# Kernel tuning notes

Measured on AMD Instinct MI355X. Metric: run time of the kernel, lower is better.

## Reference

```python
"""Hybrid diffusion / flow-matching backbone step: parallel head groups per layer
(GQA attention with qk-RMSNorm and 2-D axial rotary | short gated conv | multi-scale
pooling), each branch SiLU-gated (Mamba-block style), one combined input projection,
one output projection, adaLN shift/scale/gate modulation, context as an un-noised prefix.

Inputs:
  x_prompt (BATCH, SEQ, D_MODEL)            context tokens of new requests (group i)
  x_sample (DEC_BATCH, DEC_SEQ, D_MODEL)    noisy latent grid tokens (group ii)
  cache_k  (DEC_BATCH, DEPTH, PAST_LEN, N_KV_HEADS, HEAD_DIM)  cached context keys (qk-normed, no rotary)
  cache_v  (DEC_BATCH, DEPTH, PAST_LEN, N_KV_HEADS, HEAD_DIM)  cached context values
  c        (DEC_BATCH, D_MODEL)             conditioning vector of latent requests
  c_ctx    (D_MODEL,)                       learned constant conditioning of context tokens
  weights (stacked over DEPTH)
Output tuple:
  (y_prompt (BATCH, SEQ, D_MODEL),
   y_sample (DEC_BATCH, DEC_SEQ, D_MODEL),
   new_k    (BATCH, DEPTH, SEQ, N_KV_HEADS, HEAD_DIM),
   new_v    (BATCH, DEPTH, SEQ, N_KV_HEADS, HEAD_DIM))
"""
import jax, jax.numpy as jnp
from jax import lax
import numpy as np

D_MODEL = 1024
BATCH = 16
SEQ = 256
DEPTH = 2
DEC_BATCH = 4
DEC_SEQ = 2048
PAST_LEN = 256

GRID_W = 64
N_HEADS = 8
N_KV_HEADS = 2
HEAD_DIM = D_MODEL // 16
ATTN_W = N_HEADS * HEAD_DIM
KV_W = N_KV_HEADS * HEAD_DIM
CONV_W = D_MODEL // 4
POOL_W = D_MODEL // 4
POOL_WINDOWS = (2, 4, 8, 16)
POOL_GROUP = POOL_W // len(POOL_WINDOWS)
MIX_W = ATTN_W + CONV_W + POOL_W
SPLIT_SIZES = (ATTN_W, KV_W, KV_W, ATTN_W, CONV_W, CONV_W, CONV_W, CONV_W, POOL_W, POOL_W)
IN_W = sum(SPLIT_SIZES)
SPLIT_IDX = [int(i) for i in np.cumsum(SPLIT_SIZES)[:-1]]
CONV_K = 3
ROPE_THETA = 10000.0
Q_BLOCK = 128
EPS = 1e-6


def _rmsnorm(x, g):
    xf = x.astype(jnp.float32)
    y = xf * lax.rsqrt(jnp.mean(xf * xf, axis=-1, keepdims=True) + EPS)
    return (y * g.astype(jnp.float32)).astype(x.dtype)


def _rope_angles(n):
    rows = n // GRID_W
    row = jnp.repeat(jnp.arange(rows), GRID_W).astype(jnp.float32)
    col = jnp.tile(jnp.arange(GRID_W), rows).astype(jnp.float32)
    half = HEAD_DIM // 2
    inv = 1.0 / (ROPE_THETA ** (jnp.arange(0, half, 2, dtype=jnp.float32) / half))
    return row[:, None] * inv, col[:, None] * inv


def _rot(x, ang):
    xf = x.astype(jnp.float32)
    x1, x2 = jnp.split(xf, 2, axis=-1)
    cs = jnp.cos(ang)[None, :, None, :]
    sn = jnp.sin(ang)[None, :, None, :]
    return jnp.concatenate([x1 * cs - x2 * sn, x2 * cs + x1 * sn], axis=-1).astype(x.dtype)


def _apply_rope(x, angs):
    half = HEAD_DIM // 2
    return jnp.concatenate([_rot(x[..., :half], angs[0]), _rot(x[..., half:], angs[1])], axis=-1)


def _attend(q, k, v):
    B, S, H, D = q.shape
    KV = k.shape[2]
    G = H // KV
    nb = S // Q_BLOCK
    qb = q.reshape(B, nb, Q_BLOCK, KV, G, D).transpose(1, 0, 2, 3, 4, 5)
    scale = HEAD_DIM ** -0.5

    def one(qblk):
        s = jnp.einsum('bqkgd,btkd->bkgqt', qblk, k).astype(jnp.float32) * scale
        p = jax.nn.softmax(s, axis=-1)
        return jnp.einsum('bkgqt,btkd->bqkgd', p.astype(v.dtype), v)

    o = lax.map(one, qb)
    return o.transpose(1, 0, 2, 3, 4, 5).reshape(B, S, H * D)


def _short_conv(x, w, b):
    n = x.shape[1]
    xp = jnp.pad(x, ((0, 0), (1, 1), (0, 0)))
    return xp[:, 0:n] * w[0] + xp[:, 1:n + 1] * w[1] + xp[:, 2:n + 2] * w[2] + b


def _pool_mix(u, w_pool, scale):
    n = u.shape[1]
    uf = u.astype(jnp.float32)
    cs = jnp.concatenate([jnp.zeros_like(uf[:, :1]), jnp.cumsum(uf, axis=1)], axis=1)
    t = jnp.arange(n)
    outs = []
    for gi, win in enumerate(POOL_WINDOWS):
        sl = slice(gi * POOL_GROUP, (gi + 1) * POOL_GROUP)
        lo = jnp.clip(t - win // 2, 0, n - 1)
        hi = jnp.clip(t - win // 2 + win - 1, 0, n - 1)
        cnt = (hi - lo + 1).astype(jnp.float32)
        d = (cs[:, hi + 1, sl] - cs[:, lo, sl]) / cnt[None, :, None] - uf[:, :, sl]
        outs.append(jnp.einsum('bnc,cd->bnd', d.astype(u.dtype), w_pool[gi]))
    return jnp.concatenate(outs, axis=-1) * scale


def _layer(x, mod, norm_g, w_in, q_g, k_g, conv_w, conv_b, pool_w, pool_scale, w_out,
           angs, ctx_k, ctx_v):
    B, n, _ = x.shape
    shift, scl, gate = jnp.split(mod, 3, axis=-1)
    xn = _rmsnorm(x, norm_g) * (1 + scl) + shift
    proj = xn @ w_in
    q, k, v, z_a, h_c, b_c, c_c, z_c, u_p, z_p = jnp.split(proj, SPLIT_IDX, axis=-1)
    q = _rmsnorm(q.reshape(B, n, N_HEADS, HEAD_DIM), q_g)
    k = _rmsnorm(k.reshape(B, n, N_KV_HEADS, HEAD_DIM), k_g)
    v = v.reshape(B, n, N_KV_HEADS, HEAD_DIM)
    if angs is None:
        k_all, v_all = k, v
    else:
        q = _apply_rope(q, angs)
        k_all = jnp.concatenate([_apply_rope(k, angs), ctx_k], axis=1)
        v_all = jnp.concatenate([v, ctx_v], axis=1)
    attn = _attend(q, k_all, v_all) * jax.nn.silu(z_a)
    conv = b_c * _short_conv(c_c * h_c, conv_w, conv_b) * jax.nn.silu(z_c)
    pool = _pool_mix(u_p, pool_w, pool_scale) * jax.nn.silu(z_p)
    out = jnp.concatenate([attn, conv, pool], axis=-1) @ w_out
    return x + gate * out, k, v


def setup_inputs(seed: int = 0) -> dict:
    key = jax.random.key(seed)
    ks = jax.random.split(key, 20)
    f32 = jnp.float32
    nrm = lambda k, shape, s: jax.random.normal(k, shape, f32) * s
    return {
        "x_prompt": nrm(ks[0], (BATCH, SEQ, D_MODEL), 1.0),
        "x_sample": nrm(ks[1], (DEC_BATCH, DEC_SEQ, D_MODEL), 1.0),
        "cache_k": nrm(ks[2], (DEC_BATCH, DEPTH, PAST_LEN, N_KV_HEADS, HEAD_DIM), 1.0),
        "cache_v": nrm(ks[3], (DEC_BATCH, DEPTH, PAST_LEN, N_KV_HEADS, HEAD_DIM), 1.0),
        "c": nrm(ks[4], (DEC_BATCH, D_MODEL), 1.0),
        "c_ctx": nrm(ks[5], (D_MODEL,), 1.0),
        "norm_g": 1.0 + nrm(ks[6], (DEPTH, D_MODEL), 0.05),
        "w_ada": nrm(ks[7], (DEPTH, D_MODEL, 3 * D_MODEL), 0.5 * D_MODEL ** -0.5),
        "b_ada": nrm(ks[8], (DEPTH, 3 * D_MODEL), 0.02),
        "w_in": nrm(ks[9], (DEPTH, D_MODEL, IN_W), D_MODEL ** -0.5),
        "q_norm_g": 1.0 + nrm(ks[10], (DEPTH, HEAD_DIM), 0.05),
        "k_norm_g": 1.0 + nrm(ks[11], (DEPTH, HEAD_DIM), 0.05),
        "conv_w": nrm(ks[12], (DEPTH, CONV_K, CONV_W), CONV_K ** -0.5),
        "conv_b": nrm(ks[13], (DEPTH, CONV_W), 0.02),
        "pool_w": nrm(ks[14], (DEPTH, len(POOL_WINDOWS), POOL_GROUP, POOL_GROUP), POOL_GROUP ** -0.5),
        "pool_scale": 1.0 + nrm(ks[15], (DEPTH, POOL_W), 0.1),
        "w_out": nrm(ks[16], (DEPTH, MIX_W, D_MODEL), MIX_W ** -0.5),
        "final_g": 1.0 + nrm(ks[17], (D_MODEL,), 0.05),
    }


def reference(x_prompt, x_sample, cache_k, cache_v, c, c_ctx, norm_g, w_ada, b_ada, w_in,
              q_norm_g, k_norm_g, conv_w, conv_b, pool_w, pool_scale, w_out, final_g):
    h = x_prompt
    new_ks, new_vs = [], []
    for l in range(DEPTH):
        mod = (jax.nn.silu(c_ctx) @ w_ada[l] + b_ada[l])[None, None, :]
        h, k_l, v_l = _layer(h, mod, norm_g[l], w_in[l], q_norm_g[l], k_norm_g[l], conv_w[l],
                             conv_b[l], pool_w[l], pool_scale[l], w_out[l], None, None, None)
        new_ks.append(k_l)
        new_vs.append(v_l)
    y_prompt = _rmsnorm(h, final_g)
    new_k = jnp.stack(new_ks, axis=1)
    new_v = jnp.stack(new_vs, axis=1)

    angs = _rope_angles(x_sample.shape[1])
    z = x_sample
    for l in range(DEPTH):
        mod = (jax.nn.silu(c) @ w_ada[l] + b_ada[l])[:, None, :]
        z, _, _ = _layer(z, mod, norm_g[l], w_in[l], q_norm_g[l], k_norm_g[l], conv_w[l],
                         conv_b[l], pool_w[l], pool_scale[l], w_out[l], angs,
                         cache_k[:, l], cache_v[:, l])
    y_sample = _rmsnorm(z, final_g)
    return (y_prompt, y_sample, new_k, new_v)
```

## Files before the change

### kernel.hip

```cpp
#include <hip/hip_runtime.h>
#include <hip/hip_cooperative_groups.h>
#include <cstdint>
#include <cstdio>
namespace cg = cooperative_groups;

#define LAS __attribute__((address_space(3)))
typedef unsigned short bf16_t;
typedef short bf16x8 __attribute__((ext_vector_type(8)));
typedef short s16x4 __attribute__((ext_vector_type(4)));
typedef float f32x4 __attribute__((ext_vector_type(4)));
typedef float f32x16 __attribute__((ext_vector_type(16)));
typedef unsigned u32x4 __attribute__((ext_vector_type(4)));
typedef unsigned u32x2 __attribute__((ext_vector_type(2)));

constexpr int NTOK = 12288, NCTX = 4096, DM = 1024, INW = 2816;
constexpr size_t OUT_NK = 12582912, OUT_NV = 13631488;
constexpr float EPSF = 1e-6f;
constexpr float QSCALE = 0.125f * 1.4426950408889634f;

struct Params {
    const float *x_prompt, *x_sample, *cache_k, *cache_v, *c, *c_ctx, *norm_g, *w_ada, *b_ada, *w_in, *q_g, *k_g, *conv_w, *conv_b,
        *pool_w, *pool_scale, *w_out, *final_g;
    float* out;
    unsigned* bar;
// ... 48 lines not shown
    } while (0)

struct XcdBarrier {
    unsigned* bar;
    unsigned x;
    volatile LAS unsigned* st;
};

__device__ __forceinline__ XcdBarrier xcd_barrier_post(unsigned* bar, volatile LAS unsigned* st) {
    XcdBarrier b;
    b.bar = bar;
    b.x = xb_xcc_id();
    b.st = st;
    if (threadIdx.x == 0) (void)xb_add(&bar[XB_XCNT(b.x)], 1u);
    return b;
}
__device__ __forceinline__ void xcd_barrier_complete(unsigned* bar, unsigned x, unsigned& nloc, unsigned& nx) {
    const unsigned G = gridDim.x * gridDim.y * gridDim.z;
    unsigned sum, cnt, mine, sp = 0u;
    for (;;) {
        sum = 0u; cnt = 0u; mine = 0u;
#pragma unroll
        for (unsigned j = 0; j < 16; ++j) {
            const unsigned c = xb_ld(&bar[XB_XCNT(j)]);
            sum += c; cnt += (c > 0u) ? 1u : 0u; mine = (j == x) ? c : mine;
        }
        if (sum == G) break;
        __builtin_amdgcn_s_sleep(1);
        if ((++sp & 255u) == 0u) {
            if (xb_ld(&bar[XB_TMO])) break;
            if (sp > XB_SPIN_CAP) { atomicAdd(&bar[XB_TMO], 1u); break; }
        }
    }
    nloc = mine > 0u ? mine : 1u;
    nx = cnt > 0u ? cnt : 1u;
}
__device__ __forceinline__ void xcd_barrier(const XcdBarrier& b) {
    asm volatile("s_waitcnt vmcnt(0)" ::: "memory");
    __syncthreads();
    if (threadIdx.x == 0) {
        unsigned* bar = b.bar;
        __builtin_amdgcn_s_waitcnt(0);
        unsigned nloc = b.st[0], nx = b.st[1];
        if (nloc == 0u) { xcd_barrier_complete(bar, b.x, nloc, nx); b.st[0] = nloc; b.st[1] = nx; }
        const unsigned old = xb_add(&bar[XB_XSUB(b.x)], 1u);
        const unsigned gen = old / nloc;
        if (old + 1u == (gen + 1u) * nloc) {
            __builtin_amdgcn_fence(__ATOMIC_RELEASE, "agent");
            asm volatile("s_waitcnt vmcnt(0)" ::: "memory");
            const unsigned og = xb_add(&bar[XB_TOP], 1u);
            const unsigned tg = og / nx;
            if (og + 1u == (tg + 1u) * nx) xb_add(&bar[XB_TOPGEN], 1u);
            else XB_SPIN(xb_ld(&bar[XB_TOPGEN]) == tg, bar);
            __builtin_amdgcn_fence(__ATOMIC_ACQUIRE, "agent");
            xb_add(&bar[XB_XGEN(b.x)], 1u);
            asm volatile("s_waitcnt vmcnt(0)" ::: "memory");
        } else {
            XB_SPIN(xb_ld(&bar[XB_XGEN(b.x)]) == gen, bar);
            __builtin_amdgcn_fence(__ATOMIC_ACQUIRE, "agent");
            asm volatile("s_waitcnt vmcnt(0)" ::: "memory");
        }
    }
    __syncthreads();
}

__device__ __forceinline__ void prep_mod_item(const Params& p, int item, unsigned char* smem) {
    const int tid = otid();
    float* sc = (float*)smem;
    float* red = (float*)(smem + 20480);
    const int l = item / 96, j0 = (item % 96) * 32;
    for (int idx = tid; idx < 5120; idx += 256) {
        const int v = idx >> 10, k = idx & 1023;
        const float cv = (v == 0) ? p.c_ctx[k] : p.c[(v - 1) * 1024 + k];
        sc[idx] = cv / (1.0f + expf(-cv));
    }
    __syncthreads();
    const int cgp = tid & 7, kg = tid >> 3;
    float acc[5][4];
#pragma unroll
    for (int v = 0; v < 5; ++v)
#pragma unroll
        for (int e = 0; e < 4; ++e) acc[v][e] = 0.f;
    const float* wp = p.w_ada + (size_t)l * 1024 * 3072 + j0 + cgp * 4;
#pragma unroll 8
    for (int kk = 0; kk < 32; ++kk) {
        const int k = kk * 32 + kg;
        const f32x4 w = *(const f32x4*)(wp + (size_t)k * 3072);
#pragma unroll
        for (int v = 0; v < 5; ++v) {
            const float s = sc[v * 1024 + k];
#pragma unroll
            for (int e = 0; e < 4; ++e) acc[v][e] += s * w[e];
        }
    }
#pragma unroll
    for (int v = 0; v < 5; ++v)
#pragma unroll
        for (int e = 0; e < 4; ++e) red[kg * 160 + v * 32 + cgp * 4 + e] = acc[v][e];
    __syncthreads();
    if (tid < 160) {
        float s = 0.f;
        for (int g = 0; g < 32; ++g) s += red[g * 160 + tid];
        const int v = tid >> 5, cc = tid & 31;
        p.modv[(size_t)(l * 5 + v) * 3072 + j0 + cc] = s + p.b_ada[l * 3072 + j0 + cc];
    }
    __syncthreads();
}

__device__ __forceinline__ void prep_transpose_tile(const float* src, bf16_t* dst, int N, int k0, int n0, unsigned char* smem) {
    const int tid = otid();
    bf16_t* T = (bf16_t*)smem;
    {
        const int row = tid >> 2, seg = tid & 3;
        const float* s = src + (size_t)(k0 + row) * N + n0 + seg * 16;
        f32x4 v[4];
#pragma unroll
        for (int i = 0; i < 4; ++i) v[i] = *(const f32x4*)(s + i * 4);
#pragma unroll
        for (int i = 0; i < 4; ++i)
#pragma unroll
            for (int e = 0; e < 4; ++e) {
                const unsigned u = pk_bf16(v[i][e], 0.f);
                T[(seg * 16 + i * 4 + e) * 72 + row] = (bf16_t)(u & 0xffffu);
            }
    }
    __syncthreads();
    {
        const int n = tid >> 2, seg = tid & 3;
        const u32x4 a = *(const u32x4*)(T + n * 72 + seg * 16);
        const u32x4 b = *(const u32x4*)(T + n * 72 + seg * 16 + 8);
        bf16_t* d = dst + (size_t)(n0 + n) * 1024 + k0 + seg * 16;
        *(u32x4*)d = a;
        *(u32x4*)(d + 8) = b;
    }
    __syncthreads();
}

__device__ __forceinline__ void phase_prep(const Params& p, unsigned char* smem) {
    const int NMOD = 192, NTI = 2 * 16 * 44, NTO = 2 * 16 * 16;
    for (int it = blockIdx.x; it < NMOD + NTI + NTO; it += gridDim.x) {
        if (it < NMOD) {
            prep_mod_item(p, it, smem);
        } else if (it < NMOD + NTI) {
            const int t = it - NMOD, l = t / 704, r = t % 704, kt = r / 44, nt = r % 44;
            prep_transpose_tile(p.w_in + (size_t)l * 1024 * INW, p.WinT + (size_t)l * INW * 1024, INW, kt * 64, nt * 64, smem);
        } else {
            const int t = it - NMOD - NTI, l = t / 256, r = t % 256, kt = r / 16, nt = r % 16;
            prep_transpose_tile(p.w_out + (size_t)l * 1024 * 1024, p.WoutT + (size_t)l * 1024 * 1024, 1024, kt * 64, nt * 64, smem);
        }
    }
    const int gsz = gridDim.x * 256;
    for (int i = blockIdx.x * 256 + otid(); i < 558080; i += gsz) {
        if (i < 524288) {
            const int which = i >> 18, j = i & 262143;
            const int d = j & 63, t = (j >> 6) & 255, kvh = (j >> 14) & 1, bl = j >> 15;
            const size_t si = ((size_t)(bl * 256 + t) * 2 + kvh) * 64 + d;
            const float v = which ? p.cache_v[si] : p.cache_k[si];
            (which ? p.vc : p.kc)[j] = (bf16_t)(pk_bf16(v, 0.f) & 0xffffu);
        } else if (i < 524288 + 32768) {
            const int j = i - 524288;
            const int cc = j & 63, d = (j >> 6) & 63, lg = j >> 12;
            const float v = p.pool_w[((size_t)lg * 64 + cc) * 64 + d];
            p.PoolT[j] = (bf16_t)(pk_bf16(v, 0.f) & 0xffffu);
        } else {
            const int j = i - 524288 - 32768;
            const int a = j & 15, r = j >> 4;
            const float inv = 1.0f / powf(10000.0f, (float)(2 * a) / 32.0f);
            const float ang = (float)r * inv;
            const float kf = rintf(ang * 0.15915494309189535f);
            float rr = fmaf(-kf, 6.2831854820251465f, ang);
            rr = fmaf(-kf, -1.7484555e-7f, rr);
            p.rope[j] = cosf(rr);
            p.rope[1024 + j] = sinf(rr);
        }
    }
}

__device__ __forceinline__ float wave_sum(float v) {
#pragma unroll
    for (int o = 32; o >= 1; o >>= 1) v += __shfl_xor(v, o);
    return v;
}

__device__ __forceinline__ void phase_xn(const Params& p, int layer) {
    const int tid = otid(), lane = tid & 63, wave = tid >> 6;
    for (int tok = blockIdx.x * 4 + wave; tok < NTOK; tok += gridDim.x * 4) {
        const float* src = layer == 0 ? (tok < NCTX ? p.x_prompt + (size_t)tok * DM : p.x_sample + (size_t)(tok - NCTX) * DM) : p.h + (size_t)tok * DM;
        const int v = tok < NCTX ? 0 : 1 + ((tok - NCTX) >> 11);
        const float* mv = p.modv + (size_t)(layer * 5 + v) * 3072;
        f32x4 x[4];
        float ss = 0.f;
#pragma unroll
        for (int i = 0; i < 4; ++i) {
            x[i] = *(const f32x4*)(src + i * 256 + lane * 4);
            ss += x[i][0] * x[i][0] + x[i][1] * x[i][1] + x[i][2] * x[i][2] + x[i][3] * x[i][3];
        }
        ss = wave_sum(ss);
        const float rstd = rsqrtf(ss * (1.0f / 1024.0f) + EPSF);
#pragma unroll
        for (int i = 0; i < 4; ++i) {
            const int k = i * 256 + lane * 4;
            const f32x4 g = *(const f32x4*)(p.norm_g + layer * 1024 + k);
            const f32x4 sh = *(const f32x4*)(mv + k);
            const f32x4 sc = *(const f32x4*)(mv + 1024 + k);
            float o[4];
#pragma unroll
            for (int e = 0; e < 4; ++e) o[e] = x[i][e] * rstd * g[e] * (1.0f + sc[e]) + sh[e];
            u32x2 w;
            w.x = pk_bf16(o[0], o[1]);
            w.y = pk_bf16(o[2], o[3]);
            *(u32x2*)(p.xn + (size_t)tok * DM + k) = w;
        }
    }
}

__device__ __forceinline__ void phase_final(const Params& p) {
    const int tid = otid(), lane = tid & 63, wave = tid >> 6;
    for (int tok = blockIdx.x * 4 + wave; tok < NTOK; tok += gridDim.x * 4) {
        float* row = p.out + (size_t)tok * DM;
        f32x4 x[4];
        float ss = 0.f;
#pragma unroll
        for (int i = 0; i < 4; ++i) {
            x[i] = *(const f32x4*)(row + i * 256 + lane * 4);
            ss += x[i][0] * x[i][0] + x[i][1] * x[i][1] + x[i][2] * x[i][2] + x[i][3] * x[i][3];
        }
        ss = wave_sum(ss);
        const float rstd = rsqrtf(ss * (1.0f / 1024.0f) + EPSF);
#pragma unroll
        for (int i = 0; i < 4; ++i) {
            const int k = i * 256 + lane * 4;
            const f32x4 g = *(const f32x4*)(p.final_g + k);
            f32x4 o;
#pragma unroll
            for (int e = 0; e < 4; ++e) o[e] = x[i][e] * rstd * g[e];
            *(f32x4*)(row + k) = o;
        }
    }
}

template <int MODE, int MI>
__device__ __forceinline__ void gemm_epilogue(const Params& p, int layer, int mw, int nw, f32x4 (&acc)[MI][4], int fr, int fq) {
    if (MODE == 0) {
        const bool ctx = mw < NCTX;
        if (nw < 640) {
            const bool isq = nw < 512;
            const float* gp = (isq ? p.q_g : p.k_g) + layer * 64;
            f32x4 gv[4];
#pragma unroll
            for (int ni = 0; ni < 4; ++ni) gv[ni] = *(const f32x4*)(gp + ni * 16 + fq * 4);
#pragma unroll
            for (int mi = 0; mi < MI; ++mi) {
                const int tok = mw + mi * 16 + fr;
                float ss = 0.f;
#pragma unroll
                for (int ni = 0; ni < 4; ++ni)
#pragma unroll
                    for (int e = 0; e < 4; ++e) ss += acc[mi][ni][e] * acc[mi][ni][e];
                ss += __shfl_xor(ss, 16);
                ss += __shfl_xor(ss, 32);
                const float rstd = rsqrtf(ss * (1.0f / 64.0f) + EPSF);
                f32x4 val[4];
#pragma unroll
                for (int ni = 0; ni < 4; ++ni) val[ni] = acc[mi][ni] * rstd * gv[ni];
                if (!isq && ctx) {
                    float* nk = p.out + OUT_NK + ((size_t)((tok >> 8) * 2 + layer) * 256 + (tok & 255)) * 128 + (nw - 512) + fq * 4;
#pragma unroll
                    for (int ni = 0; ni < 4; ++ni) *(f32x4*)(nk + ni * 16) = val[ni];
                }
                if (!ctx) {
                    const int pos = (tok - NCTX) & 2047, prow = pos >> 6, pcol = pos & 63;
                    const f32x4 cr = *(const f32x4*)(p.rope + prow * 16 + fq * 4), sr = *(const f32x4*)(p.rope + 1024 + prow * 16 + fq * 4);
                    const f32x4 cc = *(const f32x4*)(p.rope + pcol * 16 + fq * 4), sn = *(const f32x4*)(p.rope + 1024 + pcol * 16 + fq * 4);
                    const f32x4 a0 = val[0], a1 = val[1], a2 = val[2], a3 = val[3];
                    val[0] = a0 * cr - a1 * sr;
                    val[1] = a1 * cr + a0 * sr;
                    val[2] = a2 * cc - a3 * sn;
                    val[3] = a3 * cc + a2 * sn;
                }
                if (isq) {
#pragma unroll
                    for (int ni = 0; ni < 4; ++ni) val[ni] = val[ni] * QSCALE;
                }
                bf16_t* pr = p.proj + (size_t)tok * INW + nw + fq * 4;
#pragma unroll
                for (int ni = 0; ni < 4; ++ni) {
                    u32x2 w;
                    w.x = pk_bf16(val[ni][0], val[ni][1]);
                    w.y = pk_bf16(val[ni][2], val[ni][3]);
                    *(u32x2*)(pr + ni * 16) = w;
                }
            }
        } else {
            const bool isv = nw < 768;
#pragma unroll
            for (int mi = 0; mi < MI; ++mi) {
                const int tok = mw + mi * 16 + fr;
                bf16_t* pr = p.proj + (size_t)tok * INW + nw + fq * 4;
#pragma unroll
                for (int ni = 0; ni < 4; ++ni) {
                    u32x2 w;
                    w.x = pk_bf16(acc[mi][ni][0], acc[mi][ni][1]);
                    w.y = pk_bf16(acc[mi][ni][2], acc[mi][ni][3]);
                    *(u32x2*)(pr + ni * 16) = w;
                }
                if (isv && ctx) {
                    float* nv = p.out + OUT_NV + ((size_t)((tok >> 8) * 2 + layer) * 256 + (tok & 255)) * 128 + (nw - 640) + fq * 4;
#pragma unroll
                    for (int ni = 0; ni < 4; ++ni) *(f32x4*)(nv + ni * 16) = acc[mi][ni];
                }
            }
        }
    } else {
        const int v = mw < NCTX ? 0 : 1 + ((mw - NCTX) >> 11);
        const float* gate = p.modv + (size_t)(layer * 5 + v) * 3072 + 2048 + nw + fq * 4;
        f32x4 gt[4];
#pragma unroll
        for (int ni = 0; ni < 4; ++ni) gt[ni] = *(const f32x4*)(gate + ni * 16);
#pragma unroll
        for (int mi = 0; mi < MI; ++mi) {
            const int tok = mw + mi * 16 + fr;
            const float* ho = (layer == 0 ? (tok < NCTX ? p.x_prompt + (size_t)tok * DM : p.x_sample + (size_t)(tok - NCTX) * DM) : p.h + (size_t)tok * DM) + nw + fq * 4;
            float* hn = (layer == 0 ? p.h : p.out) + (size_t)tok * DM + nw + fq * 4;
#pragma unroll
            for (int ni = 0; ni < 4; ++ni) {
                const f32x4 o = *(const f32x4*)(ho + ni * 16);
                *(f32x4*)(hn + ni * 16) = o + gt[ni] * acc[mi][ni];
            }
        }
    }
}

template <int MODE>
__device__ __forceinline__ void gemm_tile(const Params& p, int layer, int mt, int nt, unsigned char* smem) {
    const int tid = otid(), lane = tid & 63, wave = tid >> 6, wm = wave >> 1, wn = wave & 1;
    const int fr = lane & 15, fq = lane >> 4;
    const int m0 = mt * 128, n0 = nt * 128;
    const bf16_t* A = (MODE == 0 ? p.xn : p.mix) + (size_t)m0 * 1024;
    const bf16_t* B = (MODE == 0 ? p.WinT + (size_t)layer * INW * 1024 : p.WoutT + (size_t)layer * 1024 * 1024) + (size_t)n0 * 1024;
    f32x4 acc[4][4];
#pragma unroll
    for (int i = 0; i < 4; ++i)
#pragma unroll
        for (int j = 0; j < 4; ++j) acc[i][j] = (f32x4){0.f, 0.f, 0.f, 0.f};

    const int srow = tid >> 3, scc = tid & 7;
    const bf16_t* ag = A + (size_t)srow * 1024 + scc * 8;
    const bf16_t* bg = B + (size_t)srow * 1024 + scc * 8;
    const int wofs = srow * 128 + ((scc ^ (srow & 7)) * 16);
    u32x4 raA[4], rbA[4], raB[4], rbB[4];
    auto gload = [&](int kt, u32x4* ra, u32x4* rb) {
#pragma unroll
        for (int i = 0; i < 4; ++i) {
            ra[i] = *(const u32x4*)(ag + (size_t)i * 32 * 1024 + kt * 64);
            rb[i] = *(const u32x4*)(bg + (size_t)i * 32 * 1024 + kt * 64);
        }
    };
    auto swrite = [&](int buf, const u32x4* ra, const u32x4* rb) {
        unsigned char* Aw = smem + buf * 32768;
#pragma unroll
        for (int i = 0; i < 4; ++i) {
            *(u32x4*)(Aw + wofs + i * 4096) = ra[i];
            *(u32x4*)(Aw + 16384 + wofs + i * 4096) = rb[i];
        }
    };
    gload(0, raA, rbA);
    gload(1, raB, rbB);
    swrite(0, raA, rbA);
    __syncthreads();
    const int aro = (wm * 64 + fr) * 128, bro = (wn * 64 + fr) * 128, sw = fr & 7;
    auto step = [&](int kt, u32x4* la, u32x4* lb, const u32x4* wa, const u32x4* wb) {
        const unsigned char* As = smem + (kt & 1) * 32768;
        const unsigned char* Bs = As + 16384;
        bf16x8 af[2][4], bf[2][4];
#pragma unroll
        for (int kk = 0; kk < 2; ++kk) {
            const int co = ((kk * 4 + fq) ^ sw) * 16;
#pragma unroll
            for (int i = 0; i < 4; ++i) {
                af[kk][i] = *(const bf16x8*)(As + aro + i * 2048 + co);
                bf[kk][i] = *(const bf16x8*)(Bs + bro + i * 2048 + co);
            }
        }
        if (kt + 2 < 16) gload(kt + 2, la, lb);
        __builtin_amdgcn_sched_barrier(0);
#pragma unroll
        for (int mi = 0; mi < 4; ++mi)
// ... 40 lines not shown
        for (int i = 0; i < 2; ++i) rb[i] = *(const u32x4*)(bg + (size_t)i * 64 * 1024 + kt * 32);
    };
    auto swrite = [&](int buf, const u32x4* ra, const u32x4* rb) {
        unsigned char* Aw = smem + buf * 24576;
#pragma unroll
        for (int i = 0; i < 4; ++i) *(u32x4*)(Aw + wofs + i * 4096) = ra[i];
#pragma unroll
        for (int i = 0; i < 2; ++i) *(u32x4*)(Aw + 16384 + wofs + i * 4096) = rb[i];
    };
    gload(0, raA, rbA);
    gload(1, raB, rbB);
    swrite(0, raA, rbA);
    __syncthreads();
    const int co = (fq ^ ((4 - ((fr >> 2) & 3)) & 3)) * 16;
    const int aro = (wm * 128 + fr) * 64 + co, bro = (wn * 64 + fr) * 64 + co;
    auto step = [&](int kt, u32x4* la, u32x4* lb, const u32x4* wa, const u32x4* wb) {
        const unsigned char* As = smem + (kt & 1) * 24576;
        const unsigned char* Bs = As + 16384;
        bf16x8 af[8], bf[4];
#pragma unroll
        for (int i = 0; i < 4; ++i) bf[i] = *(const bf16x8*)(Bs + bro + i * 1024);
#pragma unroll
        for (int i = 0; i < 8; ++i) af[i] = *(const bf16x8*)(As + aro + i * 1024);
        if (kt + 2 < 32) gload(kt + 2, la, lb);
        __builtin_amdgcn_sched_barrier(0);
#pragma unroll
        for (int mi = 0; mi < 4; ++mi)
#pragma unroll
            for (int ni = 0; ni < 4; ++ni) acc[mi][ni] = __builtin_amdgcn_mfma_f32_16x16x32_bf16(bf[ni], af[mi], acc[mi][ni], 0, 0, 0);
        __builtin_amdgcn_sched_barrier(0);
        if (kt + 1 < 32) swrite((kt + 1) & 1, wa, wb);
        __builtin_amdgcn_sched_barrier(0);
#pragma unroll
        for (int mi = 4; mi < 8; ++mi)
#pragma unroll
            for (int ni = 0; ni < 4; ++ni) acc[mi][ni] = __builtin_amdgcn_mfma_f32_16x16x32_bf16(bf[ni], af[mi], acc[mi][ni], 0, 0, 0);
        __syncthreads();
    };
    for (int kt = 0; kt < 32; kt += 2) {
        step(kt, raA, rbA, raB, rbB);
        step(kt + 1, raB, rbB, raA, rbA);
    }
    gemm_epilogue<MODE, 8>(p, layer, m0 + wm * 128, n0 + wn * 64, acc, fr, fq);
}

template <int MODE>
__device__ __forceinline__ void gemm_tile256_dma(const Params& p, int layer, int mt, int nt, unsigned char* smem) {
    const int tid = otid(), lane = tid & 63, wave = tid >> 6, wm = wave >> 1, wn = wave & 1;
    const int fr = lane & 15, fq = lane >> 4;
    const int m0 = mt * 256, n0 = nt * 128;
    const bf16_t* A = (MODE == 0 ? p.xn : p.mix) + (size_t)m0 * 1024;
    const bf16_t* B = (MODE == 0 ? p.WinT + (size_t)layer * INW * 1024 : p.WoutT + (size_t)layer * 1024 * 1024) + (size_t)n0 * 1024;
    f32x4 acc[8][4];
#pragma unroll
    for (int i = 0; i < 8; ++i)
#pragma unroll
        for (int j = 0; j < 4; ++j) acc[i][j] = (f32x4){0.f, 0.f, 0.f, 0.f};
    const int lrow = lane >> 2, lc = (lane & 3) ^ ((4 - ((lane >> 4) & 3)) & 3);
    const bf16_t* agp = A + (size_t)(wave * 64 + lrow) * 1024 + lc * 8;
    const bf16_t* bgp = B + (size_t)(wave * 32 + lrow) * 1024 + lc * 8;
    LAS unsigned char* lbase = (LAS unsigned char*)smem;
    const int la_off = wave * 4096 + lane * 16, lb_off = 16384 + wave * 2048 + lane * 16;
    auto dma = [&](int kt, int stage) {
        LAS unsigned char* sb = lbase + stage * 24576;
#pragma unroll
        for (int i = 0; i < 4; ++i)
            __builtin_amdgcn_global_load_lds((const void*)(agp + (size_t)i * 16 * 1024 + kt * 32), (LAS void*)(sb + la_off + i * 1024), 16, 0, 0);
#pragma unroll
        for (int i = 0; i < 2; ++i)
            __builtin_amdgcn_global_load_lds((const void*)(bgp + (size_t)i * 16 * 1024 + kt * 32), (LAS void*)(sb + lb_off + i * 1024), 16, 0, 0);
    };
    dma(0, 0);
    dma(1, 1);
    asm volatile("s_waitcnt vmcnt(6)" ::: "memory");
    __builtin_amdgcn_s_barrier();
    const int co = (fq ^ ((4 - ((fr >> 2) & 3)) & 3)) * 16;
    const int aro = (wm * 128 + fr) * 64 + co, bro = 16384 + (wn * 64 + fr) * 64 + co;
    int st = 0, st2 = 2;
    const unsigned lds0 = (unsigned)(uintptr_t)lbase;
#pragma unroll 1
    for (int kt = 0; kt < 32; ++kt) {
        const unsigned sa = lds0 + st * 24576 + aro, sbb = lds0 + st * 24576 + bro;
        bf16x8 af[8], bf[4];
#define FRAG_RD(dst, addr, OFF) asm volatile("ds_read_b128 %0, %1 offset:" #OFF : "=v"(dst) : "v"(addr))
        FRAG_RD(bf[0], sbb, 0); FRAG_RD(bf[1], sbb, 1024); FRAG_RD(bf[2], sbb, 2048); FRAG_RD(bf[3], sbb, 3072);
        FRAG_RD(af[0], sa, 0); FRAG_RD(af[1], sa, 1024); FRAG_RD(af[2], sa, 2048); FRAG_RD(af[3], sa, 3072);
        FRAG_RD(af[4], sa, 4096); FRAG_RD(af[5], sa, 5120); FRAG_RD(af[6], sa, 6144); FRAG_RD(af[7], sa, 7168);
#undef FRAG_RD
        asm volatile("s_waitcnt lgkmcnt(0)" ::: "memory");
        __builtin_amdgcn_sched_barrier(0);
        if (kt + 2 < 32) dma(kt + 2, st2);
        __builtin_amdgcn_sched_barrier(0);
#pragma unroll
        for (int mi = 0; mi < 8; ++mi)
#pragma unroll
            for (int ni = 0; ni < 4; ++ni) acc[mi][ni] = __builtin_amdgcn_mfma_f32_16x16x32_bf16(bf[ni], af[mi], acc[mi][ni], 0, 0, 0);
        __builtin_amdgcn_sched_barrier(0);
        if (kt + 2 < 32) asm volatile("s_waitcnt vmcnt(6)" ::: "memory");
        else asm volatile("s_waitcnt vmcnt(0)" ::: "memory");
        __builtin_amdgcn_s_barrier();
        st = st == 2 ? 0 : st + 1;
        st2 = st2 == 2 ? 0 : st2 + 1;
    }
    gemm_epilogue<MODE, 8>(p, layer, m0 + wm * 128, n0 + wn * 64, acc, fr, fq);
}

template <int MODE>
__device__ __forceinline__ void phase_gemm(const Params& p, int layer, unsigned char* smem) {
    const int NT = MODE == 0 ? 22 : 8;
    const int total = 96 * NT;
    if (gridDim.x == 512) {
        const int xcd = blockIdx.x & 7, slot = blockIdx.x >> 3;
        if (MODE == 0) {
            for (int idx = slot; idx < 128; idx += 64) gemm_tile256_dma<MODE>(p, layer, xcd * 6 + idx % 6, idx / 6, smem);
            if (slot < 8) gemm_tile<MODE>(p, layer, (xcd * 6 + 2 + (slot >> 1)) * 2 + (slot & 1), 21, smem);
        } else {
            if (slot < 32) gemm_tile256_dma<MODE>(p, layer, xcd * 6 + slot % 6, slot / 6, smem);
            else {
                const int d = 32 + ((slot - 32) >> 1);
                gemm_tile<MODE>(p, layer, (xcd * 6 + d % 6) * 2 + (slot & 1), d / 6, smem);
            }
        }
    } else {
        for (int t = blockIdx.x; t < total; t += gridDim.x) gemm_tile<MODE>(p, layer, t / NT, t % NT, smem);
    }
}

template <int VAR>
__device__ __forceinline__ void attn_unit(const Params& p, int layer, int unit, unsigned char* smem) {
    const int tid = otid(), lane = tid & 63, wave = tid >> 6;
    const int r31 = lane & 31, hh = lane >> 5;
    int b, head, qblk, tokbase, nself, ntiles;
    if (unit < 512) { b = unit >> 7; head = (unit >> 4) & 7; qblk = unit & 15; tokbase = NCTX + b * 2048; nself = 2048; ntiles = 36; }
    else { const int u = unit - 512; b = u >> 4; head = (u >> 1) & 7; qblk = u & 1; tokbase = b * 256; nself = 256; ntiles = 4; }
    const int kvh = head >> 2;
    const int qtok = tokbase + qblk * 128 + wave * 32 + r31;
    bf16x8 qf[4];
    {
        const bf16_t* qp = p.proj + (size_t)qtok * INW + head * 64 + hh * 8;
#pragma unroll
        for (int ks = 0; ks < 4; ++ks) qf[ks] = *(const bf16x8*)(qp + ks * 16);
    }
    const bf16_t* kself = p.proj + (size_t)tokbase * INW + 512 + kvh * 64;
    const bf16_t* vself = p.proj + (size_t)tokbase * INW + 640 + kvh * 64;
    const bf16_t* kcache = p.kc + (size_t)((b * 2 + layer) * 2 + kvh) * 256 * 64;
    const bf16_t* vcache = p.vc + (size_t)((b * 2 + layer) * 2 + kvh) * 256 * 64;
    const int srow = tid >> 3, scc = tid & 7;
    const int kwo = srow * 128 + ((scc ^ ((srow >> 1) & 7)) * 16);
    const int vwo = srow * 128 + ((scc ^ (((srow >> 1) & 1) << 2)) * 16);
    u32x4 rkA[2], rvA[2], rkB[2], rvB[2];
    auto gload = [&](int j, u32x4* rk, u32x4* rv) {
        const int key0 = j * 64;
#pragma unroll
        for (int i = 0; i < 2; ++i) {
            const int row = srow + 32 * i;
            if (key0 < nself) {
                rk[i] = *(const u32x4*)(kself + (size_t)(key0 + row) * INW + scc * 8);
                rv[i] = *(const u32x4*)(vself + (size_t)(key0 + row) * INW + scc * 8);
            } else {
                rk[i] = *(const u32x4*)(kcache + (size_t)(key0 - nself + row) * 64 + scc * 8);
                rv[i] = *(const u32x4*)(vcache + (size_t)(key0 - nself + row) * 64 + scc * 8);
            }
        }
    };
    auto swrite = [&](int buf, const u32x4* rk, const u32x4* rv) {
        unsigned char* kb = smem + buf * 16384;
        unsigned char* vb = kb + 8192;
#pragma unroll
        for (int i = 0; i < 2; ++i) {
            *(u32x4*)(kb + kwo + i * 32 * 128) = rk[i];
            *(u32x4*)(vb + vwo + i * 32 * 128) = rv[i];
        }
    };
    f32x16 o[2];
#pragma unroll
    for (int i = 0; i < 16; ++i) { o[0][i] = 0.f; o[1][i] = 0.f; }
    float mrun = 0.f, mmax = -1e30f, lrun = 0.f;
    f32x16 negm, zero16;
#pragma unroll
    for (int i = 0; i < 16; ++i) { negm[i] = 0.f; zero16[i] = 0.f; }
    bool shifted = false;
    gload(0, rkA, rvA);
    swrite(0, rkA, rvA);
    if (ntiles > 1) gload(1, rkB, rvB);
    __syncthreads();
    const int kro = r31 * 128, ksw = (r31 >> 1) & 7;
    const int vq = 4 * hh + ((lane & 15) >> 2);
// ... 314 lines not shown
```

Before: 640.7 us.

## Batch prep/norm loads, stage GEMM epilogues through LDS, split MFMA waits

Several changes at once. The prep phase now transposes weights with register-held column strips instead of LDS tiles, vectorizes the KV-cache conversion and separates its loops. The xn and final RMSNorm phases process six tokens per wave so their loads are batched. The 256-wide DMA GEMM stages its output tile through LDS so global stores are coalesced: bf16 projection rows in mode 0, and the residual-plus-gate update in mode 1. The main loop splits the MFMA batch around a partial lgkmcnt wait to overlap LDS reads with compute. These add register pressure and extra barriers.

Measured after the change: 595.1 us. 7.1% less time.

```diff
diff --git a/kernel.hip b/kernel.hip
--- a/kernel.hip
+++ b/kernel.hip
@@ -154,10 +154,13 @@
 #pragma unroll
         for (int e = 0; e < 4; ++e) acc[v][e] = 0.f;
     const float* wp = p.w_ada + (size_t)l * 1024 * 3072 + j0 + cgp * 4;
-#pragma unroll 8
+    f32x4 wreg[32];
+#pragma unroll
+    for (int kk = 0; kk < 32; ++kk) wreg[kk] = *(const f32x4*)(wp + (size_t)(kk * 32 + kg) * 3072);
+#pragma unroll
     for (int kk = 0; kk < 32; ++kk) {
         const int k = kk * 32 + kg;
-        const f32x4 w = *(const f32x4*)(wp + (size_t)k * 3072);
+        const f32x4 w = wreg[kk];
 #pragma unroll
         for (int v = 0; v < 5; ++v) {
             const float s = sc[v * 1024 + k];
@@ -179,72 +182,61 @@
     __syncthreads();
 }
 
-__device__ __forceinline__ void prep_transpose_tile(const float* src, bf16_t* dst, int N, int k0, int n0, unsigned char* smem) {
-    const int tid = otid();
-    bf16_t* T = (bf16_t*)smem;
-    {
-        const int row = tid >> 2, seg = tid & 3;
-        const float* s = src + (size_t)(k0 + row) * N + n0 + seg * 16;
-        f32x4 v[4];
-#pragma unroll
-        for (int i = 0; i < 4; ++i) v[i] = *(const f32x4*)(s + i * 4);
-#pragma unroll
-        for (int i = 0; i < 4; ++i)
-#pragma unroll
-            for (int e = 0; e < 4; ++e) {
-                const unsigned u = pk_bf16(v[i][e], 0.f);
-                T[(seg * 16 + i * 4 + e) * 72 + row] = (bf16_t)(u & 0xffffu);
-            }
-    }
-    __syncthreads();
-    {
-        const int n = tid >> 2, seg = tid & 3;
-        const u32x4 a = *(const u32x4*)(T + n * 72 + seg * 16);
-        const u32x4 b = *(const u32x4*)(T + n * 72 + seg * 16 + 8);
-        bf16_t* d = dst + (size_t)(n0 + n) * 1024 + k0 + seg * 16;
-        *(u32x4*)d = a;
-        *(u32x4*)(d + 8) = b;
-    }
-    __syncthreads();
+__device__ __forceinline__ void prep_transpose_item(const float* src, bf16_t* dst, int N, int k0, int n0) {
+    const int n = n0 + otid();
+    const float* sp = src + (size_t)k0 * N + n;
+    float v[64];
+#pragma unroll
+    for (int i = 0; i < 64; ++i) v[i] = sp[(size_t)i * N];
+    bf16_t* d = dst + (size_t)n * 1024 + k0;
+#pragma unroll
+    for (int c = 0; c < 8; ++c) {
+        u32x4 w;
+        w.x = pk_bf16(v[c * 8 + 0], v[c * 8 + 1]);
+        w.y = pk_bf16(v[c * 8 + 2], v[c * 8 + 3]);
+        w.z = pk_bf16(v[c * 8 + 4], v[c * 8 + 5]);
+        w.w = pk_bf16(v[c * 8 + 6], v[c * 8 + 7]);
+        *(u32x4*)(d + c * 8) = w;
+    }
 }
 
 __device__ __forceinline__ void phase_prep(const Params& p, unsigned char* smem) {
-    const int NMOD = 192, NTI = 2 * 16 * 44, NTO = 2 * 16 * 16;
-    for (int it = blockIdx.x; it < NMOD + NTI + NTO; it += gridDim.x) {
-        if (it < NMOD) {
-            prep_mod_item(p, it, smem);
-        } else if (it < NMOD + NTI) {
-            const int t = it - NMOD, l = t / 704, r = t % 704, kt = r / 44, nt = r % 44;
-            prep_transpose_tile(p.w_in + (size_t)l * 1024 * INW, p.WinT + (size_t)l * INW * 1024, INW, kt * 64, nt * 64, smem);
+    for (int it = (int)gridDim.x - 1 - (int)blockIdx.x; it < 192; it += gridDim.x) prep_mod_item(p, it, smem);
+    const int NTI = 2 * 11 * 16, NTO = 2 * 4 * 16;
+    for (int it = blockIdx.x; it < NTI + NTO; it += gridDim.x) {
+        if (it < NTI) {
+            const int l = it / 176, r = it % 176, kt = r / 11, nt = r % 11;
+            prep_transpose_item(p.w_in + (size_t)l * 1024 * INW, p.WinT + (size_t)l * INW * 1024, INW, kt * 64, nt * 256);
         } else {
-            const int t = it - NMOD - NTI, l = t / 256, r = t % 256, kt = r / 16, nt = r % 16;
-            prep_transpose_tile(p.w_out + (size_t)l * 1024 * 1024, p.WoutT + (size_t)l * 1024 * 1024, 1024, kt * 64, nt * 64, smem);
+            const int t = it - NTI, l = t / 64, r = t % 64, kt = r / 4, nt = r % 4;
+            prep_transpose_item(p.w_out + (size_t)l * 1024 * 1024, p.WoutT + (size_t)l * 1024 * 1024, 1024, kt * 64, nt * 256);
         }
     }
     const int gsz = gridDim.x * 256;
-    for (int i = blockIdx.x * 256 + otid(); i < 558080; i += gsz) {
-        if (i < 524288) {
-            const int which = i >> 18, j = i & 262143;
-            const int d = j & 63, t = (j >> 6) & 255, kvh = (j >> 14) & 1, bl = j >> 15;
-            const size_t si = ((size_t)(bl * 256 + t) * 2 + kvh) * 64 + d;
-            const float v = which ? p.cache_v[si] : p.cache_k[si];
-            (which ? p.vc : p.kc)[j] = (bf16_t)(pk_bf16(v, 0.f) & 0xffffu);
-        } else if (i < 524288 + 32768) {
-            const int j = i - 524288;
-            const int cc = j & 63, d = (j >> 6) & 63, lg = j >> 12;
-            const float v = p.pool_w[((size_t)lg * 64 + cc) * 64 + d];
-            p.PoolT[j] = (bf16_t)(pk_bf16(v, 0.f) & 0xffffu);
-        } else {
-            const int j = i - 524288 - 32768;
-            const int a = j & 15, r = j >> 4;
-            const float inv = 1.0f / powf(10000.0f, (float)(2 * a) / 32.0f);
-            const float ang = (float)r * inv;
-            const float kf = rintf(ang * 0.15915494309189535f);
-            float rr = fmaf(-kf, 6.2831854820251465f, ang);
-            rr = fmaf(-kf, -1.7484555e-7f, rr);
-            p.rope[j] = cosf(rr);
-            p.rope[1024 + j] = sinf(rr);
-        }
+    for (int i = blockIdx.x * 256 + otid(); i < 131072; i += gsz) {
+        const int which = i >> 16, j4 = (i & 65535) * 4;
+        const int d = j4 & 63, t = (j4 >> 6) & 255, kvh = (j4 >> 14) & 1, bl = j4 >> 15;
+        const size_t si = ((size_t)(bl * 256 + t) * 2 + kvh) * 64 + d;
+        const f32x4 v = *(const f32x4*)((which ? p.cache_v : p.cache_k) + si);
+        u32x2 w;
+        w.x = pk_bf16(v[0], v[1]);
+        w.y = pk_bf16(v[2], v[3]);
+        *(u32x2*)((which ? p.vc : p.kc) + j4) = w;
+    }
+    for (int j = blockIdx.x * 256 + otid(); j < 32768; j += gsz) {
+        const int cc = j & 63, d = (j >> 6) & 63, lg = j >> 12;
+        const float v = p.pool_w[((size_t)lg * 64 + cc) * 64 + d];
+        p.PoolT[j] = (bf16_t)(pk_bf16(v, 0.f) & 0xffffu);
+    }
+    for (int j = blockIdx.x * 256 + otid(); j < 1024; j += gsz) {
+        const int a = j & 15, r = j >> 4;
+        const float inv = 1.0f / powf(10000.0f, (float)(2 * a) / 32.0f);
+        const float ang = (float)r * inv;
+        const float kf = rintf(ang * 0.15915494309189535f);
+        float rr = fmaf(-kf, 6.2831854820251465f, ang);
+        rr = fmaf(-kf, -1.7484555e-7f, rr);
+        p.rope[j] = cosf(rr);
+        p.rope[1024 + j] = sinf(rr);
     }
 }
 
@@ -256,63 +248,73 @@
 
 __device__ __forceinline__ void phase_xn(const Params& p, int layer) {
     const int tid = otid(), lane = tid & 63, wave = tid >> 6;
-    for (int tok = blockIdx.x * 4 + wave; tok < NTOK; tok += gridDim.x * 4) {
-        const float* src = layer == 0 ? (tok < NCTX ? p.x_prompt + (size_t)tok * DM : p.x_sample + (size_t)(tok - NCTX) * DM) : p.h + (size_t)tok * DM;
-        const int v = tok < NCTX ? 0 : 1 + ((tok - NCTX) >> 11);
-        const float* mv = p.modv + (size_t)(layer * 5 + v) * 3072;
-        f32x4 x[4];
-        float ss = 0.f;
-#pragma unroll
-        for (int i = 0; i < 4; ++i) {
-            x[i] = *(const f32x4*)(src + i * 256 + lane * 4);
-            ss += x[i][0] * x[i][0] + x[i][1] * x[i][1] + x[i][2] * x[i][2] + x[i][3] * x[i][3];
-        }
-        ss = wave_sum(ss);
-        const float rstd = rsqrtf(ss * (1.0f / 1024.0f) + EPSF);
-#pragma unroll
-        for (int i = 0; i < 4; ++i) {
-            const int k = i * 256 + lane * 4;
-            const f32x4 g = *(const f32x4*)(p.norm_g + layer * 1024 + k);
-            const f32x4 sh = *(const f32x4*)(mv + k);
-            const f32x4 sc = *(const f32x4*)(mv + 1024 + k);
-            float o[4];
-#pragma unroll
-            for (int e = 0; e < 4; ++e) o[e] = x[i][e] * rstd * g[e] * (1.0f + sc[e]) + sh[e];
-            u32x2 w;
-            w.x = pk_bf16(o[0], o[1]);
-            w.y = pk_bf16(o[2], o[3]);
-            *(u32x2*)(p.xn + (size_t)tok * DM + k) = w;
+    const int nw = gridDim.x * 4, w = blockIdx.x * 4 + wave;
+    for (int t0 = w * 6; t0 < NTOK; t0 += nw * 6) {
+        f32x4 x[6][4];
+#pragma unroll
+        for (int u = 0; u < 6; ++u) {
+            const int tok = t0 + u;
+            const float* src = layer == 0 ? (tok < NCTX ? p.x_prompt + (size_t)tok * DM : p.x_sample + (size_t)(tok - NCTX) * DM) : p.h + (size_t)tok * DM;
+#pragma unroll
+            for (int i = 0; i < 4; ++i) x[u][i] = *(const f32x4*)(src + i * 256 + lane * 4);
+        }
+#pragma unroll
+        for (int u = 0; u < 6; ++u) {
+            const int tok = t0 + u;
+            const int v = tok < NCTX ? 0 : 1 + ((tok - NCTX) >> 11);
+            const float* mv = p.modv + (size_t)(layer * 5 + v) * 3072;
+            float ss = 0.f;
+#pragma unroll
+            for (int i = 0; i < 4; ++i) ss += x[u][i][0] * x[u][i][0] + x[u][i][1] * x[u][i][1] + x[u][i][2] * x[u][i][2] + x[u][i][3] * x[u][i][3];
+            ss = wave_sum(ss);
+            const float rstd = rsqrtf(ss * (1.0f / 1024.0f) + EPSF);
+#pragma unroll
+            for (int i = 0; i < 4; ++i) {
+                const int k = i * 256 + lane * 4;
+                const f32x4 g = *(const f32x4*)(p.norm_g + layer * 1024 + k);
+                const f32x4 sh = *(const f32x4*)(mv + k);
+                const f32x4 sc = *(const f32x4*)(mv + 1024 + k);
+                float o[4];
+#pragma unroll
+                for (int e = 0; e < 4; ++e) o[e] = x[u][i][e] * rstd * g[e] * (1.0f + sc[e]) + sh[e];
+                u32x2 wv;
+                wv.x = pk_bf16(o[0], o[1]);
+                wv.y = pk_bf16(o[2], o[3]);
+                *(u32x2*)(p.xn + (size_t)tok * DM + k) = wv;
+            }
         }
     }
 }
 
 __device__ __forceinline__ void phase_final(const Params& p) {
     const int tid = otid(), lane = tid & 63, wave = tid >> 6;
-    for (int tok = blockIdx.x * 4 + wave; tok < NTOK; tok += gridDim.x * 4) {
-        float* row = p.out + (size_t)tok * DM;
-        f32x4 x[4];
-        float ss = 0.f;
-#pragma unroll
-        for (int i = 0; i < 4; ++i) {
-            x[i] = *(const f32x4*)(row + i * 256 + lane * 4);
-            ss += x[i][0] * x[i][0] + x[i][1] * x[i][1] + x[i][2] * x[i][2] + x[i][3] * x[i][3];
-        }
-        ss = wave_sum(ss);
-        const float rstd = rsqrtf(ss * (1.0f / 1024.0f) + EPSF);
-#pragma unroll
-        for (int i = 0; i < 4; ++i) {
-            const int k = i * 256 + lane * 4;
-            const f32x4 g = *(const f32x4*)(p.final_g + k);
-            f32x4 o;
-#pragma unroll
-            for (int e = 0; e < 4; ++e) o[e] = x[i][e] * rstd * g[e];
-            *(f32x4*)(row + k) = o;
-        }
-    }
-}
-
-template <int MODE, int MI>
-__device__ __forceinline__ void gemm_epilogue(const Params& p, int layer, int mw, int nw, f32x4 (&acc)[MI][4], int fr, int fq) {
+    const int nw = gridDim.x * 4, w = blockIdx.x * 4 + wave;
+    f32x4 g[4];
+#pragma unroll
+    for (int i = 0; i < 4; ++i) g[i] = *(const f32x4*)(p.final_g + i * 256 + lane * 4);
+    for (int t0 = w * 6; t0 < NTOK; t0 += nw * 6) {
+        f32x4 x[6][4];
+#pragma unroll
+        for (int u = 0; u < 6; ++u)
+#pragma unroll
+            for (int i = 0; i < 4; ++i) x[u][i] = *(const f32x4*)(p.out + (size_t)(t0 + u) * DM + i * 256 + lane * 4);
+#pragma unroll
+        for (int u = 0; u < 6; ++u) {
+            float* row = p.out + (size_t)(t0 + u) * DM;
+            float ss = 0.f;
+#pragma unroll
+            for (int i = 0; i < 4; ++i) ss += x[u][i][0] * x[u][i][0] + x[u][i][1] * x[u][i][1] + x[u][i][2] * x[u][i][2] + x[u][i][3] * x[u][i][3];
+            ss = wave_sum(ss);
+            const float rstd = rsqrtf(ss * (1.0f / 1024.0f) + EPSF);
+#pragma unroll
+            for (int i = 0; i < 4; ++i) *(f32x4*)(row + i * 256 + lane * 4) = x[u][i] * rstd * g[i];
+        }
+    }
+}
+
+template <int MODE, int MI, int STG = 0>
+__device__ __forceinline__ void gemm_epilogue(const Params& p, int layer, int mw, int nw, f32x4 (&acc)[MI][4], int fr, int fq,
+                                              unsigned char* ct = nullptr, int m0t = 0, int n0t = 0) {
     if (MODE == 0) {
         const bool ctx = mw < NCTX;
         if (nw < 640) {
@@ -360,7 +362,8 @@
                     u32x2 w;
                     w.x = pk_bf16(val[ni][0], val[ni][1]);
                     w.y = pk_bf16(val[ni][2], val[ni][3]);
-                    *(u32x2*)(pr + ni * 16) = w;
+                    if (STG) *(u32x2*)(ct + (tok - m0t) * 272 + (nw - n0t + fq * 4 + ni * 16) * 2) = w;
+                    else *(u32x2*)(pr + ni * 16) = w;
                 }
             }
         } else {
@@ -374,7 +377,8 @@
                     u32x2 w;
                     w.x = pk_bf16(acc[mi][ni][0], acc[mi][ni][1]);
                     w.y = pk_bf16(acc[mi][ni][2], acc[mi][ni][3]);
-                    *(u32x2*)(pr + ni * 16) = w;
+                    if (STG) *(u32x2*)(ct + (tok - m0t) * 272 + (nw - n0t + fq * 4 + ni * 16) * 2) = w;
+                    else *(u32x2*)(pr + ni * 16) = w;
                 }
                 if (isv && ctx) {
                     float* nv = p.out + OUT_NV + ((size_t)((tok >> 8) * 2 + layer) * 256 + (tok & 255)) * 128 + (nw - 640) + fq * 4;
@@ -581,17 +585,25 @@
     for (int kt = 0; kt < 32; ++kt) {
         const unsigned sa = lds0 + st * 24576 + aro, sbb = lds0 + st * 24576 + bro;
         bf16x8 af[8], bf[4];
-#define FRAG_RD(dst, addr, OFF) asm volatile("ds_read_b128 %0, %1 offset:" #OFF : "=v"(dst) : "v"(addr))
+#define FRAG_RD(dst, addr, OFF) asm volatile("ds_read_b128 %0, %1 offset:" #OFF : "=&v"(dst) : "v"(addr))
         FRAG_RD(bf[0], sbb, 0); FRAG_RD(bf[1], sbb, 1024); FRAG_RD(bf[2], sbb, 2048); FRAG_RD(bf[3], sbb, 3072);
         FRAG_RD(af[0], sa, 0); FRAG_RD(af[1], sa, 1024); FRAG_RD(af[2], sa, 2048); FRAG_RD(af[3], sa, 3072);
         FRAG_RD(af[4], sa, 4096); FRAG_RD(af[5], sa, 5120); FRAG_RD(af[6], sa, 6144); FRAG_RD(af[7], sa, 7168);
 #undef FRAG_RD
+        __builtin_amdgcn_sched_barrier(0);
+        if (kt + 2 < 32) dma(kt + 2, st2);
+        __builtin_amdgcn_sched_barrier(0);
+        asm volatile("s_waitcnt lgkmcnt(4)" ::: "memory");
+        __builtin_amdgcn_sched_barrier(0);
+#pragma unroll
+        for (int mi = 0; mi < 4; ++mi)
+#pragma unroll
+            for (int ni = 0; ni < 4; ++ni) acc[mi][ni] = __builtin_amdgcn_mfma_f32_16x16x32_bf16(bf[ni], af[mi], acc[mi][ni], 0, 0, 0);
+        __builtin_amdgcn_sched_barrier(0);
         asm volatile("s_waitcnt lgkmcnt(0)" ::: "memory");
         __builtin_amdgcn_sched_barrier(0);
-        if (kt + 2 < 32) dma(kt + 2, st2);
-        __builtin_amdgcn_sched_barrier(0);
-#pragma unroll
-        for (int mi = 0; mi < 8; ++mi)
+#pragma unroll
+        for (int mi = 4; mi < 8; ++mi)
 #pragma unroll
             for (int ni = 0; ni < 4; ++ni) acc[mi][ni] = __builtin_amdgcn_mfma_f32_16x16x32_bf16(bf[ni], af[mi], acc[mi][ni], 0, 0, 0);
         __builtin_amdgcn_sched_barrier(0);
@@ -601,7 +613,45 @@
         st = st == 2 ? 0 : st + 1;
         st2 = st2 == 2 ? 0 : st2 + 1;
     }
-    gemm_epilogue<MODE, 8>(p, layer, m0 + wm * 128, n0 + wn * 64, acc, fr, fq);
+    if (MODE == 0) {
+        gemm_epilogue<0, 8, 1>(p, layer, m0 + wm * 128, n0 + wn * 64, acc, fr, fq, smem, m0, n0);
+        __syncthreads();
+        u32x4 cv[16];
+#pragma unroll
+        for (int i = 0; i < 16; ++i) { const int e = tid + 256 * i; cv[i] = *(const u32x4*)(smem + (e >> 4) * 272 + (e & 15) * 16); }
+#pragma unroll
+        for (int i = 0; i < 16; ++i) { const int e = tid + 256 * i; *(u32x4*)(p.proj + (size_t)(m0 + (e >> 4)) * INW + n0 + (e & 15) * 8) = cv[i]; }
+        __syncthreads();
+    } else {
+#pragma unroll 1
+        for (int pass = 0; pass < 2; ++pass) {
+            if (wm == pass) {
+#pragma unroll
+                for (int mi = 0; mi < 8; ++mi)
+#pragma unroll
+                    for (int ni = 0; ni < 4; ++ni) *(f32x4*)(smem + (mi * 16 + fr) * 528 + (wn * 64 + ni * 16 + fq * 4) * 4) = acc[mi][ni];
+            }
+            __syncthreads();
+            const int rbase = m0 + pass * 128;
+            const int c4 = (tid & 31) * 4;
+            f32x4 ho[16];
+#pragma unroll
+            for (int i = 0; i < 16; ++i) {
+                const int tok = rbase + (tid >> 5) + 8 * i;
+                const float* hp = (layer == 0 ? (tok < NCTX ? p.x_prompt + (size_t)tok * DM : p.x_sample + (size_t)(tok - NCTX) * DM) : p.h + (size_t)tok * DM) + n0 + c4;
+                ho[i] = *(const f32x4*)hp;
+            }
+            const int v = rbase < NCTX ? 0 : 1 + ((rbase - NCTX) >> 11);
+            const f32x4 gt = *(const f32x4*)(p.modv + (size_t)(layer * 5 + v) * 3072 + 2048 + n0 + c4);
+#pragma unroll
+            for (int i = 0; i < 16; ++i) {
+                const int row = (tid >> 5) + 8 * i, tok = rbase + row;
+                const f32x4 a = *(const f32x4*)(smem + row * 528 + c4 * 4);
+                *(f32x4*)((layer == 0 ? p.h : p.out) + (size_t)tok * DM + n0 + c4) = ho[i] + gt * a;
+            }
+            __syncthreads();
+        }
+    }
 }
 
 template <int MODE>
```
